# Performance work log

Hardware: AMD Instinct MI355X
Metric: run time of the kernel (lower is better)

## Reference

```python
import math
import jax, jax.numpy as jnp
from jax import lax

D_MODEL = 1024
BATCH = 16
SEQ = 256
DEPTH = 2
DEC_BATCH = 8
DEC_SEQ = 1024
PAST_LEN = 512

GRID_W = 64
N_EVEN = (DEPTH + 1) // 2
N_ODD = DEPTH // 2
EPS = 1e-6
FOURIER_GROUPS = 4
FOURIER_GROUP_W = D_MODEL // 16
FOURIER_W = FOURIER_GROUPS * FOURIER_GROUP_W
HEAD_DIM = 64
N_Q_HEADS = (D_MODEL - FOURIER_W) // HEAD_DIM
N_KV_HEADS = N_Q_HEADS // 3
GQA_GROUP = N_Q_HEADS // N_KV_HEADS
Q_W = N_Q_HEADS * HEAD_DIM
KV_W = N_KV_HEADS * HEAD_DIM
EVEN_IN = FOURIER_W + Q_W + 2 * KV_W
EVEN_MIX = FOURIER_W + Q_W
Q_BLOCK = 128
ROPE_THETA = 10000.0
AX_PAIRS = HEAD_DIM // 4
CONV_W = 4
LRU_W = D_MODEL // 2
LRU_BLOCKS = 8
LRU_BLOCK_W = LRU_W // LRU_BLOCKS
LRU_C = 8.0
SSD_INNER = D_MODEL
SSD_HEAD_P = 64
SSD_HEADS = SSD_INNER // SSD_HEAD_P
SSD_GROUPS = 2
SSD_STATE = 64
SSD_CHUNK = 128
SSD_CONV_CH = SSD_INNER + 2 * SSD_GROUPS * SSD_STATE
ODD_IN = 2 * LRU_W + SSD_INNER + SSD_CONV_CH + 2 * SSD_HEADS
ODD_MIX = LRU_W + SSD_INNER
D_FF = -(-(8 * D_MODEL) // (3 * 256)) * 256


def rmsnorm(x, g):
    xf = x.astype(jnp.float32)
    y = xf * lax.rsqrt(jnp.mean(xf * xf, axis=-1, keepdims=True) + EPS)
    return (y * g.astype(jnp.float32)).astype(x.dtype)


def modulation(cond, w, b):
    m = jax.nn.silu(cond) @ w + b
    return [t[:, None, :] for t in jnp.split(m, 6, axis=-1)]


def centred_dwconv(x, w, b):
    y = lax.conv_general_dilated(
        x, w.astype(x.dtype)[:, None, :], window_strides=(1,),
        padding=[((CONV_W - 1) // 2, CONV_W // 2)],
        dimension_numbers=("NWC", "WIO", "NWC"), feature_group_count=x.shape[-1])
    return y + b.astype(x.dtype)


def swiglu(h, w1, w3, w2):
    return (jax.nn.silu(h @ w1) * (h @ w3)) @ w2


def fourier_mix(f):
    B, S, _ = f.shape
    fg = f.astype(jnp.float32).reshape(B, S, FOURIER_GROUPS, FOURIER_GROUP_W)
    out = jnp.fft.fft2(fg, axes=(1, 3), norm="ortho").real
    return out.reshape(B, S, FOURIER_W).astype(f.dtype)


def axial_rope_tables(S):
    rows = S // GRID_W
    row = jnp.repeat(jnp.arange(rows, dtype=jnp.float32), GRID_W)
    col = jnp.tile(jnp.arange(GRID_W, dtype=jnp.float32), rows)
    freqs = ROPE_THETA ** (-jnp.arange(AX_PAIRS, dtype=jnp.float32) / AX_PAIRS)
    ang = jnp.stack([row[:, None] * freqs, col[:, None] * freqs], axis=1)
    return jnp.cos(ang), jnp.sin(ang)


def apply_axial_rope(x, cos, sin):
    B, S, H, _ = x.shape
    xa = x.astype(jnp.float32).reshape(B, S, H, 2, 2, AX_PAIRS)
    x1, x2 = xa[..., 0, :], xa[..., 1, :]
    c = cos[None, :, None]
    s = sin[None, :, None]
    out = jnp.stack([x1 * c - x2 * s, x2 * c + x1 * s], axis=-2)
    return out.reshape(x.shape).astype(x.dtype)


def block_attention(q, k, v):
    B, S, _, _ = q.shape
    nb = S // Q_BLOCK
    qb = q.reshape(B, nb, Q_BLOCK, N_KV_HEADS, GQA_GROUP, HEAD_DIM).transpose(1, 0, 2, 3, 4, 5)
    kf = k.astype(jnp.float32)
    vf = v.astype(jnp.float32)
    scale = HEAD_DIM ** -0.5

    def one_block(qblk):
        s = jnp.einsum("bqhgd,bkhd->bhgqk", qblk.astype(jnp.float32), kf) * scale
        p = jax.nn.softmax(s, axis=-1)
        return jnp.einsum("bhgqk,bkhd->bqhgd", p, vf)

    o = lax.map(one_block, qb)
    return o.transpose(1, 0, 2, 3, 4, 5).reshape(B, S, Q_W).astype(q.dtype)


def even_mixer(h, w_in, q_norm, k_norm, w_out, ctx_kv):
    B, S, _ = h.shape
    p = h @ w_in
    f, q, k, v = jnp.split(p, [FOURIER_W, FOURIER_W + Q_W, FOURIER_W + Q_W + KV_W], axis=-1)
    fo = fourier_mix(f)
    q = rmsnorm(q.reshape(B, S, N_Q_HEADS, HEAD_DIM), q_norm)
    k = rmsnorm(k.reshape(B, S, N_KV_HEADS, HEAD_DIM), k_norm)
    v = v.reshape(B, S, N_KV_HEADS, HEAD_DIM)
    if ctx_kv is None:
        ao = block_attention(q, k, v)
        kv_out = (k, v)
    else:
        cos, sin = axial_rope_tables(S)
        q = apply_axial_rope(q, cos, sin)
        kl = apply_axial_rope(k, cos, sin)
        ck, cv = ctx_kv
        keys = jnp.concatenate([kl, ck.astype(kl.dtype)], axis=1)
        vals = jnp.concatenate([v, cv.astype(v.dtype)], axis=1)
        ao = block_attention(q, keys, vals)
        kv_out = None
    return jnp.concatenate([fo, ao], axis=-1) @ w_out, kv_out


def linear_scan(a, b, h0, reverse):
    if reverse:
        a = jnp.flip(a, axis=1)
        b = jnp.flip(b, axis=1)
    b = b.at[:, 0].add(a[:, 0] * h0)

    def combine(l, r):
        return (l[0] * r[0], r[0] * l[1] + r[1])

    _, h = lax.associative_scan(combine, (a, b), axis=1)
    final = h[:, -1]
    if reverse:
        h = jnp.flip(h, axis=1)
    return h, final


def rglru_direction(xc, wa, ba, wx, bx, lam, h0, reverse):
    B, S, _ = xc.shape
    xf = xc.astype(jnp.float32)
    xb = xf.reshape(B, S, LRU_BLOCKS, LRU_BLOCK_W)
    r = jax.nn.sigmoid(jnp.einsum("bshi,hij->bshj", xb, wa.astype(jnp.float32)).reshape(B, S, LRU_W)
                       + ba.astype(jnp.float32))
    i = jax.nn.sigmoid(jnp.einsum("bshi,hij->bshj", xb, wx.astype(jnp.float32)).reshape(B, S, LRU_W)
                       + bx.astype(jnp.float32))
    log_a = -LRU_C * r * jax.nn.softplus(-lam.astype(jnp.float32))
    a = jnp.exp(log_a)
    b = jnp.sqrt(-jnp.expm1(2.0 * log_a)) * (i * xf)
    return linear_scan(a, b, h0.astype(jnp.float32), reverse)


def ssd_direction(x, dt, A, Bm, Cm, h0, reverse):
    if reverse:
        x, dt, Bm, Cm = (jnp.flip(t, axis=1) for t in (x, dt, Bm, Cm))
    Bsz, L = x.shape[:2]
    nc = L // SSD_CHUNK
    Q = SSD_CHUNK
    G = SSD_GROUPS
    Hg = SSD_HEADS // G
    xc = x.reshape(Bsz, nc, Q, G, Hg, SSD_HEAD_P)
    dtc = dt.reshape(Bsz, nc, Q, G, Hg)
    Bc = Bm.reshape(Bsz, nc, Q, G, SSD_STATE)
    Cc = Cm.reshape(Bsz, nc, Q, G, SSD_STATE)
    acs = jnp.cumsum(dtc * A.reshape(G, Hg), axis=2)
    diff = acs[:, :, :, None] - acs[:, :, None, :]
    causal = jnp.tril(jnp.ones((Q, Q), dtype=bool))[:, :, None, None]
    decay = jnp.exp(jnp.where(causal, diff, -jnp.inf))
    cb = jnp.einsum("bcqgn,bckgn->bcqkg", Cc, Bc)
    y_diag = jnp.einsum("bcqkg,bcqkgh,bckgh,bckghp->bcqghp", cb, decay, dtc, xc)
    decay_end = jnp.exp(acs[:, :, -1:] - acs)
    states = jnp.einsum("bckgn,bckgh,bckghp->bcghpn", Bc, decay_end * dtc, xc)
    chunk_decay = jnp.exp(acs[:, :, -1])

    def step(h_prev, inp):
        st, dec = inp
        return dec[..., None, None] * h_prev + st, h_prev

    h0g = h0.reshape(Bsz, G, Hg, SSD_HEAD_P, SSD_STATE)
    h_final, h_in = lax.scan(step, h0g, (jnp.moveaxis(states, 1, 0), jnp.moveaxis(chunk_decay, 1, 0)))
    h_in = jnp.moveaxis(h_in, 0, 1)
    y_off = jnp.einsum("bcqgn,bcghpn,bcqgh->bcqghp", Cc, h_in, jnp.exp(acs))
    y = (y_diag + y_off).reshape(Bsz, L, SSD_HEADS, SSD_HEAD_P)
    if reverse:
        y = jnp.flip(y, axis=1)
    return y, h_final.reshape(Bsz, SSD_HEADS, SSD_HEAD_P, SSD_STATE)


def odd_mixer(h, w_in, conv_lru_w, conv_lru_b, lru_wa, lru_ba, lru_wx, lru_bx, lru_lambda,
              conv_ssd_w, conv_ssd_b, ssd_dt_bias, ssd_a_log, ssd_d, ssd_norm, w_out,
              lru_h0, ssd_h0):
    B, S, _ = h.shape
    f32 = jnp.float32
    p = h @ w_in
    g, xl, z, xbc, dt = jnp.split(
        p, [LRU_W, 2 * LRU_W, 2 * LRU_W + SSD_INNER, 2 * LRU_W + SSD_INNER + SSD_CONV_CH], axis=-1)
    xc = centred_dwconv(xl, conv_lru_w, conv_lru_b)
    y_f, hl_f = rglru_direction(xc, lru_wa[0], lru_ba[0], lru_wx[0], lru_bx[0], lru_lambda[0],
                                lru_h0[:, 0], False)
    y_b, hl_b = rglru_direction(xc, lru_wa[1], lru_ba[1], lru_wx[1], lru_bx[1], lru_lambda[1],
                                lru_h0[:, 1], True)
    y_lru = ((y_f + y_b) * jax.nn.gelu(g.astype(f32))).astype(h.dtype)
    xbc = jax.nn.silu(centred_dwconv(xbc, conv_ssd_w, conv_ssd_b)).astype(f32)
    xs, Bm, Cm = jnp.split(xbc, [SSD_INNER, SSD_INNER + SSD_GROUPS * SSD_STATE], axis=-1)
    xs = xs.reshape(B, S, SSD_HEADS, SSD_HEAD_P)
    Bm = Bm.reshape(B, S, SSD_GROUPS, SSD_STATE)
    Cm = Cm.reshape(B, S, SSD_GROUPS, SSD_STATE)
    dt = dt.astype(f32)
    dt_f = jax.nn.softplus(dt[..., :SSD_HEADS] + ssd_dt_bias[0].astype(f32))
    dt_b = jax.nn.softplus(dt[..., SSD_HEADS:] + ssd_dt_bias[1].astype(f32))
    A_f = -jnp.exp(ssd_a_log[0].astype(f32))
    A_b = -jnp.exp(ssd_a_log[1].astype(f32))
    ys_f, hs_f = ssd_direction(xs, dt_f, A_f, Bm, Cm, ssd_h0[:, 0].astype(f32), False)
    ys_b, hs_b = ssd_direction(xs, dt_b, A_b, Bm, Cm, ssd_h0[:, 1].astype(f32), True)
    y = ys_f + ys_b + ssd_d.astype(f32)[:, None] * xs
    y = (y.reshape(B, S, SSD_INNER) * jax.nn.silu(z.astype(f32)))
    y_ssd = rmsnorm(y, ssd_norm).astype(h.dtype)
    out = jnp.concatenate([y_lru, y_ssd], axis=-1) @ w_out
    return out, jnp.stack([hl_f, hl_b], axis=1), jnp.stack([hs_f, hs_b], axis=1)


def run_trunk(x, cond, p, ctx_k, ctx_v, ctx_lru, ctx_ssd, is_ctx):
    B = x.shape[0]
    new_k, new_v, new_lru, new_ssd = [], [], [], []
    for l in range(DEPTH):
        sm, cm, gm, sf, cf, gf = modulation(cond, p["w_ada"][l], p["b_ada"][l])
        hmix = rmsnorm(x, p["norm_mix"][l]) * (1 + cm) + sm
        j = l // 2
        if l % 2 == 0:
            kv = None if is_ctx else (ctx_k[:, j], ctx_v[:, j])
            out, kv_new = even_mixer(hmix, p["w_in_even"][j], p["q_norm"][j], p["k_norm"][j],
                                     p["w_out_even"][j], kv)
            if is_ctx:
                new_k.append(kv_new[0])
                new_v.append(kv_new[1])
        else:
            if is_ctx:
# ... rest of the reference not shown
```

## Files before the change

### kernel.hip

```cpp
#include <hip/hip_runtime.h>
#include <hip/hip_bf16.h>
#include <hip/hip_cooperative_groups.h>
#include <cstdio>
#include <cstring>
namespace cg = cooperative_groups;

typedef unsigned short u16;
using bf16x8 = __attribute__((ext_vector_type(8))) short;
using bf16x4 = __attribute__((ext_vector_type(4))) short;
using f32x4 = __attribute__((ext_vector_type(4))) float;

#define MFMA(a, b, c) __builtin_amdgcn_mfma_f32_16x16x32_bf16(a, b, c, 0, 0, 0)
#define LOG2E 1.4426950408889634f

constexpr int T_ALL = 12288;
constexpr int T_CTX = 4096;
constexpr int SMEM_BYTES = 81664;
constexpr int LDT = 72;

constexpr size_t OFF_WIE = 0;
constexpr size_t OFF_WOE = OFF_WIE + 3670016;
constexpr size_t OFF_WIO = OFF_WOE + 2097152;
constexpr size_t OFF_WOO = OFF_WIO + 7077888;
constexpr size_t OFF_W13 = OFF_WOO + 3145728;
// ... 414 lines not shown
}

struct TrDesc { const float* src; u16* dst; int lds, nvalid, ldd, mode, rowoff, k0, n0; };
__device__ __forceinline__ TrDesc tr_desc(const Params& P, int j) {
  TrDesc d; int ntn; d.mode = 0; d.rowoff = 0;
  if (j < 320) { d.src = P.in[12] + 256; d.lds = 1536; d.nvalid = 1280; d.dst = (u16*)(P.ws + OFF_WIE); d.ldd = 1024; d.rowoff = 512; ntn = 20; }
  else if ((j -= 320) < 256) { d.src = P.in[15]; d.lds = 1024; d.nvalid = 1024; d.dst = (u16*)(P.ws + OFF_WOE); d.ldd = 1024; ntn = 16; }
  else if ((j -= 256) < 864) { d.src = P.in[16]; d.lds = 3360; d.nvalid = 3360; d.dst = (u16*)(P.ws + OFF_WIO); d.ldd = 1024; ntn = 54; }
  else if ((j -= 864) < 384) { d.src = P.in[30]; d.lds = 1024; d.nvalid = 1024; d.dst = (u16*)(P.ws + OFF_WOO); d.ldd = 1536; ntn = 16; }
  else if ((j -= 384) < 2816) {
    int q = j / 704; j -= q * 704; int l = q >> 1, w3 = q & 1;
    d.src = (w3 ? P.in[32] : P.in[31]) + (size_t)l * 1024 * 2816; d.lds = 2816; d.nvalid = 2816;
    d.dst = (u16*)(P.ws + OFF_W13) + (size_t)l * 5632 * 1024; d.ldd = 1024; d.mode = 1; d.rowoff = w3 * 16; ntn = 44;
  } else {
    j -= 2816; int l = j / 704; j -= l * 704;
    d.src = P.in[33] + (size_t)l * 2816 * 1024; d.lds = 1024; d.nvalid = 1024;
    d.dst = (u16*)(P.ws + OFF_W2) + (size_t)l * 1024 * 2816; d.ldd = 2816; ntn = 16;
  }
  const int kt = j / ntn, nt = j - kt * ntn;
  d.k0 = kt * 64; d.n0 = nt * 64;
  return d;
}
__device__ __forceinline__ void tr_load(const TrDesc& d, int tid, float4 (&v)[4]) {
#pragma unroll
  for (int i = 0; i < 4; i++) {
    const int r = i * 16 + (tid >> 4), n = d.n0 + (tid & 15) * 4;
    v[i] = make_float4(0.f, 0.f, 0.f, 0.f);
    if (n < d.nvalid) v[i] = *(const float4*)(d.src + (size_t)(d.k0 + r) * d.lds + n);
  }
}
__device__ __forceinline__ void tr_emit(const TrDesc& d, int tid, const float4 (&v)[4], float* tile) {
#pragma unroll
  for (int i = 0; i < 4; i++) {
    const int r = i * 16 + (tid >> 4), c4 = (tid & 15) * 4;
    tile[r * 65 + c4] = v[i].x; tile[r * 65 + c4 + 1] = v[i].y; tile[r * 65 + c4 + 2] = v[i].z; tile[r * 65 + c4 + 3] = v[i].w;
  }
  __syncthreads();
#pragma unroll
  for (int i = 0; i < 4; i++) {
    const int n = i * 16 + (tid >> 4), k4 = (tid & 15) * 4;
    const int ng = d.n0 + n;
    const int row = d.mode ? ((ng >> 4) * 32 + (ng & 15) + d.rowoff) : (ng + d.rowoff);
    uint2 o;
    o.x = pack2(tile[(k4 + 0) * 65 + n], tile[(k4 + 1) * 65 + n]);
    o.y = pack2(tile[(k4 + 2) * 65 + n], tile[(k4 + 3) * 65 + n]);
    *(uint2*)(d.dst + (size_t)row * d.ldd + d.k0 + k4) = o;
  }
  __syncthreads();
}
__device__ __forceinline__ void phase_prep(const Params& P, char* smem, int* qsh) {
  const int tid = threadIdx.x, nb = gridDim.x, bid = blockIdx.x;
  const int lane = tid & 63, wave = tid >> 6;
  float* tile = (float*)smem;
  float* tabc = (float*)(smem + 16640);
  float* tabs = tabc + 64;
  float* sc = (float*)(smem + 20480);
  float* red = (float*)(smem + 20480 + 36864);
  {
    float* prm = (float*)(P.ws + OFF_PRM);
    const int gt = bid * 256 + tid, gs = nb * 256;
#define PCOPY(SRC, OFF, N) for (int i = gt; i < (N); i += gs) prm[(OFF) + i] = (SRC)[i];
    PCOPY(P.in[10], PRM_NORM_MIX, 2048) PCOPY(P.in[11], PRM_NORM_FFN, 2048) PCOPY(P.in[13], PRM_QN, 64) PCOPY(P.in[14], PRM_KN, 64)
    PCOPY(P.in[17], PRM_CLW, 2048) PCOPY(P.in[18], PRM_CLB, 512) PCOPY(P.in[20], PRM_LBA, 1024) PCOPY(P.in[22], PRM_LBX, 1024)
    PCOPY(P.in[23], PRM_LAM, 1024) PCOPY(P.in[24], PRM_CSW, 5120) PCOPY(P.in[25], PRM_CSB, 1280) PCOPY(P.in[26], PRM_DTB, 32)
    PCOPY(P.in[27], PRM_ALOG, 32) PCOPY(P.in[28], PRM_SSDD, 16) PCOPY(P.in[29], PRM_SNORM, 1024)
    PCOPY(P.in[19], PRM_LWA, 65536) PCOPY(P.in[21], PRM_LWX, 65536)
#undef PCOPY
  }
  bool sc_ready = false;
  constexpr int N_MOD = 384, N_FF = 64, N_TR = 6048, N_DFT = 544, N_CACHE = 512;
  constexpr int N_ALL = N_MOD + N_FF + N_TR + N_DFT + N_CACHE;
  for (int it = bid; it < N_ALL; it += nb) {
    int j = it;
    if (j < N_MOD) {
      if (!sc_ready) {
        for (int i = tid; i < 9 * 1024; i += 256) {
          int r = i >> 10, k = i & 1023;
          float c = r < 8 ? P.in[2][r * 1024 + k] : P.in[7][k];
          sc[i] = silu_f(c);
        }
        __syncthreads();
        sc_ready = true;
      }
      const int l = j / 192, n0 = (j % 192) * 32;
      const int cgp = tid & 7, kl = tid >> 3;
      float acc[9][4];
#pragma unroll
      for (int r = 0; r < 9; r++)
#pragma unroll
        for (int c = 0; c < 4; c++) acc[r][c] = 0.f;
      const float* w = P.in[8] + (size_t)l * 1024 * 6144 + n0 + cgp * 4;
#pragma unroll 4
      for (int i = 0; i < 32; i++) {
        const int k = i * 32 + kl;
        const float4 wv = *(const float4*)(w + (size_t)k * 6144);
#pragma unroll
        for (int r = 0; r < 9; r++) {
          const float s = sc[r * 1024 + k];
          acc[r][0] += s * wv.x; acc[r][1] += s * wv.y; acc[r][2] += s * wv.z; acc[r][3] += s * wv.w;
        }
      }
#pragma unroll
      for (int r = 0; r < 9; r++)
#pragma unroll
        for (int c = 0; c < 4; c++) {
          float v = acc[r][c];
          v += __shfl_xor(v, 8); v = xor16_sum(v); v = xor32_sum(v);
          acc[r][c] = v;
        }
      if (lane < 8) {
#pragma unroll
        for (int r = 0; r < 9; r++)
#pragma unroll
          for (int c = 0; c < 4; c++) red[(wave * 9 + r) * 32 + cgp * 4 + c] = acc[r][c];
      }
      __syncthreads();
      float* MOD = (float*)(P.ws + OFF_MOD);
      for (int i = tid; i < 288; i += 256) {
        int r = i >> 5, c = i & 31;
        float s = red[(0 * 9 + r) * 32 + c] + red[(1 * 9 + r) * 32 + c] + red[(2 * 9 + r) * 32 + c] + red[(3 * 9 + r) * 32 + c];
        MOD[(l * 9 + r) * 6144 + n0 + c] = s + P.in[9][l * 6144 + n0 + c];
      }
      __syncthreads();
      continue;
    }
    j -= N_MOD;
    if (j < N_FF) {
      const int g = j >> 4, kt = j & 15;
      if (tid < 64) { tabc[tid] = cospif(tid / 32.0f); tabs[tid] = sinpif(tid / 32.0f); }
      const float* src = P.in[12] + (size_t)(kt * 64) * 1536 + g * 64;
#pragma unroll
      for (int i = 0; i < 4; i++) {
        int r = i * 16 + (tid >> 4), c4 = (tid & 15) * 4;
        float4 v = *(const float4*)(src + (size_t)r * 1536 + c4);
        tile[r * 65 + c4] = v.x; tile[r * 65 + c4 + 1] = v.y; tile[r * 65 + c4 + 2] = v.z; tile[r * 65 + c4 + 3] = v.w;
      }
      __syncthreads();
      const int np = tid & 127, kh = tid >> 7;
      const int wsel = np >> 6, cp = np & 63;
      float acc[32];
#pragma unroll
      for (int i = 0; i < 32; i++) acc[i] = 0.f;
      for (int c = 0; c < 64; c++) {
        const int idx = (c * cp) & 63;
        const float coef = wsel ? tabs[idx] : tabc[idx];
#pragma unroll
        for (int i = 0; i < 32; i++) acc[i] += tile[(kh * 32 + i) * 65 + c] * coef;
      }
      u16* dst = (u16*)(P.ws + OFF_WIE) + (size_t)(g * 128 + np) * 1024 + kt * 64 + kh * 32;
#pragma unroll
      for (int i = 0; i < 4; i++) {
        uint4 o;
        o.x = pack2(acc[i * 8 + 0], acc[i * 8 + 1]); o.y = pack2(acc[i * 8 + 2], acc[i * 8 + 3]);
        o.z = pack2(acc[i * 8 + 4], acc[i * 8 + 5]); o.w = pack2(acc[i * 8 + 6], acc[i * 8 + 7]);
        *(uint4*)(dst + i * 8) = o;
      }
      __syncthreads();
      continue;
    }
    j -= N_FF;
    if (j < N_TR) continue;
    j -= N_TR;
    if (j < N_DFT) {
      if (j < 512) {
        u16* D = (u16*)(P.ws + OFF_D1K);
        const int e0 = j * 4096;
        for (int i = 0; i < 16; i++) {
          int e = e0 + i * 256 + tid;
          int sp = e >> 11, k = e & 2047;
          float v;
          if (k < 1024) { int r = (sp * k) & 1023; v = cospif(r * (1.0f / 512.0f)); }
          else { int r = (sp * (k - 1024)) & 1023; v = -sinpif(r * (1.0f / 512.0f)); }
          D[e] = f2bf(v * (1.0f / 256.0f));
        }
      } else {
        u16* D = (u16*)(P.ws + OFF_D256);
        const int e0 = (j - 512) * 4096;
        for (int i = 0; i < 16; i++) {
          int e = e0 + i * 256 + tid;
          int sp = e >> 9, k = e & 511;
          float v;
          if (k < 256) { int r = (sp * k) & 255; v = cospif(r * (1.0f / 128.0f)); }
          else { int r = (sp * (k - 256)) & 255; v = -sinpif(r * (1.0f / 128.0f)); }
          D[e] = f2bf(v * (1.0f / 128.0f));
        }
      }
      continue;
    }
    j -= N_DFT;
    {
      const bool isv = j >= 256;
      const int e0 = (isv ? j - 256 : j) * 4096;
      const float* src = isv ? P.in[4] : P.in[3];
      u16* KB = (u16*)(P.ws + OFF_KBS);
      u16* VT = (u16*)(P.ws + OFF_VTS);
      for (int i = 0; i < 16; i++) {
        int e = e0 + i * 256 + tid;
        int b = e >> 17, p = (e >> 8) & 511, h = (e >> 6) & 3, d = e & 63;
        u16 v = f2bf(src[e]);
        if (!isv) KB[((size_t)(b * 4 + h) * 1536 + 1024 + p) * 64 + d] = v;
        else VT[((size_t)(b * 4 + h) * 64 + d) * 1536 + 1024 + p] = v;
      }
    }
  }
  {
    unsigned* ctr = (unsigned*)(P.ws + OFF_BAR + 20480);
    for (;;) {
      const int k = queue_next(ctr, qsh);
      const int j0 = 2 * k;
      if (j0 >= N_TR) break;
      const TrDesc d0 = tr_desc(P, j0);
      const TrDesc d1 = tr_desc(P, j0 + 1);
      float4 v0[4], v1[4];
      tr_load(d0, tid, v0);
      tr_load(d1, tid, v1);
      tr_emit(d0, tid, v0, tile);
      tr_emit(d1, tid, v1, tile);
    }
  }
}

__device__ __forceinline__ void phase_norm(const Params& P, int l, int which) {
  const int tid = threadIdx.x, lane = tid & 63, wave = tid >> 6;
  const float* MOD = (const float*)(P.ws + OFF_MOD);
  const float* gvec = PRM(P, (which ? PRM_NORM_FFN : PRM_NORM_MIX) + l * 1024);
  u16* H = (u16*)(P.ws + OFF_H);
  const int nwaves = gridDim.x * 4;
  const int rpw = (T_ALL + nwaves - 1) / nwaves;
  const int r0 = (blockIdx.x * 4 + wave) * rpw;
  const int r1 = min(r0 + rpw, T_ALL);
  constexpr int NR = 3;
  const int osh = (which ? 3 : 0) * 1024, osc = (which ? 4 : 1) * 1024;
  float4 gm[4], sh[4];
  int cached = -1;
  for (int t0 = r0; t0 < r1; t0 += NR) {
    float4 v[NR][4];
#pragma unroll
    for (int r = 0; r < NR; r++) {
      const int t = min(t0 + r, r1 - 1);
      const float* x = (l == 0 && which == 0) ? xin(P, t) : P.out + (size_t)t * 1024;
#pragma unroll
      for (int j = 0; j < 4; j++) v[r][j] = *(const float4*)(x + j * 256 + lane * 4);
    }
    float ss[NR];
#pragma unroll
    for (int r = 0; r < NR; r++) {
      float a = 0.f;
#pragma unroll
      for (int j = 0; j < 4; j++) a += v[r][j].x * v[r][j].x + v[r][j].y * v[r][j].y + v[r][j].z * v[r][j].z + v[r][j].w * v[r][j].w;
      ss[r] = a;
    }
#pragma unroll
    for (int o = 32; o >= 1; o >>= 1) {
#pragma unroll
      for (int r = 0; r < NR; r++) ss[r] += __shfl_xor(ss[r], o);
    }
#pragma unroll
    for (int r = 0; r < NR; r++) {
      const int t = t0 + r;
      if (t >= r1) continue;
      const int cr = cond_row(t);
      if (cr != cached) {
        cached = cr;
        const float* mb = MOD + (size_t)(l * 9 + cr) * 6144;
#pragma unroll
        for (int j = 0; j < 4; j++) {
          const int c = j * 256 + lane * 4;
          const float4 g = *(const float4*)(gvec + c);
          const float4 cm = *(const float4*)(mb + osc + c);
          sh[j] = *(const float4*)(mb + osh + c);
          gm[j] = make_float4(g.x * (1.f + cm.x), g.y * (1.f + cm.y), g.z * (1.f + cm.z), g.w * (1.f + cm.w));
        }
      }
      const float rs = rsqrtf(ss[r] * (1.0f / 1024.0f) + 1e-6f);
#pragma unroll
      for (int j = 0; j < 4; j++) {
        const int c = j * 256 + lane * 4;
        uint2 o;
        o.x = pack2(v[r][j].x * rs * gm[j].x + sh[j].x, v[r][j].y * rs * gm[j].y + sh[j].y);
        o.y = pack2(v[r][j].z * rs * gm[j].z + sh[j].z, v[r][j].w * rs * gm[j].w + sh[j].w);
        *(uint2*)(H + (size_t)t * 1024 + c) = o;
      }
    }
  }
}

__device__ __forceinline__ void phase_gemm_in_even(const Params& P, char* smem) {
  const int tid = threadIdx.x, lane = tid & 63, wave = tid >> 6;
  const int wm = wave >> 1, wn = wave & 1, fr = lane & 15, fq = lane >> 4;
  const u16* A = (const u16*)(P.ws + OFF_H);
  const u16* W = (const u16*)(P.ws + OFF_WIE);
  constexpr int MT = 48, NT = 14;
  for (TileIter ti(MT * NT); ti.cur < ti.end; ti.cur += ti.step) {
    int mtile, ntile;
    tile_coords(ti.cur, MT, NT, mtile, ntile);
    const int m0 = mtile * 256, n0 = ntile * 128;
    f32x4 acc[8][4];
    const bool swap = (ntile >= 4 && ntile < 12);
    if (swap) gemm_mainloop<true, 8>(A + (size_t)m0 * 1024, 1024, W + (size_t)n0 * 1024, 1024, 1024, (u16*)smem, acc);
    else gemm_mainloop<false, 8>(A + (size_t)m0 * 1024, 1024, W + (size_t)n0 * 1024, 1024, 1024, (u16*)smem, acc);
    const bool smp = m0 >= T_CTX;
    int fr_e = fr, fq_e = fq;
    asm volatile("" : "+v"(fr_e), "+v"(fq_e));
    if (ntile < 4) {
      const int g = ntile;
      u16* YT; int S, seq, sbase;
      if (smp) { YT = (u16*)(P.ws + OFF_YTS); S = 1024; seq = (m0 - T_CTX) >> 10; sbase = (m0 - T_CTX) & 1023; }
      else { YT = (u16*)(P.ws + OFF_YTC); S = 256; seq = m0 >> 8; sbase = m0 & 255; }
      u16* base = YT + (size_t)seq * 256 * 2 * S;
#pragma unroll
      for (int mt = 0; mt < 8; mt++)
#pragma unroll
        for (int nt = 0; nt < 4; nt++) {
          const int s = sbase + wm * 128 + mt * 16 + fq_e * 4;
          const int cp = nt * 16 + fr_e;
          uint2 o;
          o.x = pack2(acc[mt][nt][0], acc[mt][nt][1]);
          o.y = pack2(acc[mt][nt][2], acc[mt][nt][3]);
          *(uint2*)(base + (size_t)(g * 64 + cp) * 2 * S + wn * S + s) = o;
        }
    } else if (ntile < 12) {
      const bool isq = ntile < 10;
      const int hcol = n0 + wn * 64 - (isq ? 512 : 1280);
      const int head = hcol >> 6;
      const float* gn = PRM(P, isq ? PRM_QN : PRM_KN);
#pragma unroll
      for (int mt = 0; mt < 8; mt++) {
        __builtin_amdgcn_sched_barrier(0);
        const int t = m0 + wm * 128 + mt * 16 + fr_e;
        float ss = 0.f;
#pragma unroll
        for (int nt = 0; nt < 4; nt++)
#pragma unroll
          for (int r = 0; r < 4; r++) ss += acc[mt][nt][r] * acc[mt][nt][r];
        ss = xor16_sum(ss);
        ss = xor32_sum(ss);
        const float rs = rsqrtf(ss * (1.0f / 64.0f) + 1e-6f);
#pragma unroll
        for (int nt = 0; nt < 4; nt++) {
          const float4 g4 = *(const float4*)(gn + nt * 16 + fq_e * 4);
          acc[mt][nt][0] *= rs * g4.x; acc[mt][nt][1] *= rs * g4.y; acc[mt][nt][2] *= rs * g4.z; acc[mt][nt][3] *= rs * g4.w;
        }
        if (!smp && !isq) {
          float* nk = P.out + 12582912 + (size_t)t * 256 + head * 64;
#pragma unroll
          for (int nt = 0; nt < 4; nt++)
            *(float4*)(nk + nt * 16 + fq_e * 4) = make_float4(acc[mt][nt][0], acc[mt][nt][1], acc[mt][nt][2], acc[mt][nt][3]);
        }
        if (smp) {
          const int s = (t - T_CTX) & 1023;
          const float prow = (float)(s >> 6), pcol = (float)(s & 63);
#pragma unroll
          for (int r = 0; r < 4; r++) {
            const float fre = exp2f(-(float)(fq_e * 4 + r) * (13.287712379549449f / 16.0f));
            const float a0 = prow * fre, a1 = pcol * fre;
            const float c0 = __cosf(a0), s0 = __sinf(a0), c1 = __cosf(a1), s1 = __sinf(a1);
            const float x1 = acc[mt][0][r], x2 = acc[mt][1][r];
            acc[mt][0][r] = x1 * c0 - x2 * s0; acc[mt][1][r] = x2 * c0 + x1 * s0;
            const float y1 = acc[mt][2][r], y2 = acc[mt][3][r];
            acc[mt][2][r] = y1 * c1 - y2 * s1; acc[mt][3][r] = y2 * c1 + y1 * s1;
          }
        }
        if (isq) {
          const float qs = 0.125f * LOG2E;
          u16* q = (u16*)(P.ws + OFF_QB) + (size_t)t * 768 + head * 64;
#pragma unroll
          for (int nt = 0; nt < 4; nt++) {
            uint2 o;
            o.x = pack2(acc[mt][nt][0] * qs, acc[mt][nt][1] * qs);
            o.y = pack2(acc[mt][nt][2] * qs, acc[mt][nt][3] * qs);
            *(uint2*)(q + nt * 16 + fq_e * 4) = o;
          }
        } else {
          u16* kb;
          if (smp) { int sq = (t - T_CTX) >> 10, key = (t - T_CTX) & 1023; kb = (u16*)(P.ws + OFF_KBS) + ((size_t)(sq * 4 + head) * 1536 + key) * 64; }
          else { int sq = t >> 8, key = t & 255; kb = (u16*)(P.ws + OFF_KBC) + ((size_t)(sq * 4 + head) * 256 + key) * 64; }
#pragma unroll
          for (int nt = 0; nt < 4; nt++) {
            uint2 o;
            o.x = pack2(acc[mt][nt][0], acc[mt][nt][1]);
            o.y = pack2(acc[mt][nt][2], acc[mt][nt][3]);
            *(uint2*)(kb + nt * 16 + fq_e * 4) = o;
          }
        }
      }
    } else {
      const int head = (n0 + wn * 64 - 1536) >> 6;
#pragma unroll
      for (int mt = 0; mt < 8; mt++) {
        const int t = m0 + wm * 128 + mt * 16 + fq_e * 4;
#pragma unroll
        for (int nt = 0; nt < 4; nt++) {
          const int d = nt * 16 + fr_e;
          uint2 o;
          o.x = pack2(acc[mt][nt][0], acc[mt][nt][1]);
          o.y = pack2(acc[mt][nt][2], acc[mt][nt][3]);
          if (smp) {
            int sq = (t - T_CTX) >> 10, key = (t - T_CTX) & 1023;
            *(uint2*)((u16*)(P.ws + OFF_VTS) + ((size_t)(sq * 4 + head) * 64 + d) * 1536 + key) = o;
          } else {
            int sq = t >> 8, key = t & 255;
            *(uint2*)((u16*)(P.ws + OFF_VTC) + ((size_t)(sq * 4 + head) * 64 + d) * 256 + key) = o;
            float* nv = P.out + 13631488 + (size_t)t * 256 + head * 64 + d;
#pragma unroll
            for (int r = 0; r < 4; r++) nv[(size_t)r * 256] = acc[mt][nt][r];
          }
        }
      }
    }
  }
}

__device__ __forceinline__ void phase_gemm_resid(const Params& P, char* smem, const u16* A, int lda, const u16* W, int K,
                                 int l, int gate_idx, bool from_x) {
  const int tid = threadIdx.x, lane = tid & 63, wave = tid >> 6;
  const int wm = wave >> 1, wn = wave & 1, fr = lane & 15, fq = lane >> 4;
  const float* MOD = (const float*)(P.ws + OFF_MOD);
  constexpr int MT = 64, NT = 8;
  for (TileIter ti(MT * NT); ti.cur < ti.end; ti.cur += ti.step) {
    int mtile, ntile;
    tile_coords(ti.cur, MT, NT, mtile, ntile);
    const int m0 = mtile * 192, n0 = ntile * 128;
    f32x4 acc[6][4];
    gemm_mainloop<true, 6>(A + (size_t)m0 * lda, lda, W + (size_t)n0 * K, K, K, (u16*)smem, acc);
#pragma unroll
    for (int mt = 0; mt < 6; mt++) {
      const int t = m0 + wm * 96 + mt * 16 + fr;
      const float* gp = MOD + (size_t)(l * 9 + cond_row(t)) * 6144 + gate_idx * 1024;
      const float* bp = from_x ? xin(P, t) : P.out + (size_t)t * 1024;
      float* op = P.out + (size_t)t * 1024;
#pragma unroll
      for (int nt = 0; nt < 4; nt++) {
        const int n = n0 + wn * 64 + nt * 16 + fq * 4;
        const float4 g = *(const float4*)(gp + n);
        const float4 b = *(const float4*)(bp + n);
        float4 o;
        o.x = b.x + g.x * acc[mt][nt][0]; o.y = b.y + g.y * acc[mt][nt][1];
        o.z = b.z + g.z * acc[mt][nt][2]; o.w = b.w + g.w * acc[mt][nt][3];
        *(float4*)(op + n) = o;
      }
    }
  }
}

template <int MTW>
__device__ __forceinline__ void ffn_up_tile(const u16* A, const u16* W, u16* U, char* smem, int m0, int n0) {
  const int tid = threadIdx.x, lane = tid & 63, wave = tid >> 6;
  const int wm = wave >> 1, wn = wave & 1, fr = lane & 15, fq = lane >> 4;
  f32x4 acc[MTW][4];
  gemm_mainloop<true, MTW>(A + (size_t)m0 * 1024, 1024, W + (size_t)n0 * 1024, 1024, 1024, (u16*)smem, acc);
#pragma unroll
  for (int mt = 0; mt < MTW; mt++) {
    const int t = m0 + wm * (16 * MTW) + mt * 16 + fr;
#pragma unroll
    for (int np = 0; np < 2; np++) {
      const int f = ((n0 + wn * 64) >> 1) + np * 16 + fq * 4;
      float r[4];
#pragma unroll
      for (int q = 0; q < 4; q++) r[q] = silu_f(acc[mt][np * 2][q]) * acc[mt][np * 2 + 1][q];
      uint2 o;
      o.x = pack2(r[0], r[1]); o.y = pack2(r[2], r[3]);
      *(uint2*)(U + (size_t)t * 2816 + f) = o;
    }
  }
}

__device__ __forceinline__ void phase_gemm_ffn_up(const Params& P, char* smem, int l) {
  const u16* A = (const u16*)(P.ws + OFF_H);
  const u16* W = (const u16*)(P.ws + OFF_W13) + (size_t)l * 5632 * 1024;
  u16* U = (u16*)(P.ws + OFF_R1);
  constexpr int MT = 48, NT = 44;
  constexpr int NFULL = 2048;
  for (TileIter ti(NFULL); ti.cur < ti.end; ti.cur += ti.step) {
    int mtile, ntile;
    tile_coords(ti.cur, MT, NT, mtile, ntile);
    ffn_up_tile<8>(A, W, U, smem, mtile * 256, ntile * 128);
  }
  for (TileIter ti((MT * NT - NFULL) * 4); ti.cur < ti.end; ti.cur += ti.step) {
    int mtile, ntile;
    tile_coords(NFULL + (ti.cur >> 2), MT, NT, mtile, ntile);
    ffn_up_tile<2>(A, W, U, smem, mtile * 256 + (ti.cur & 3) * 64, ntile * 128);
  }
}

__device__ __forceinline__ void phase_gemm_in_odd(const Params& P, char* smem) {
  const int tid = threadIdx.x, lane = tid & 63, wave = tid >> 6;
  const int wm = wave >> 1, wn = wave & 1, fr = lane & 15, fq = lane >> 4;
  const u16* A = (const u16*)(P.ws + OFF_H);
  const u16* W = (const u16*)(P.ws + OFF_WIO);
  u16* PO = (u16*)(P.ws + OFF_R1);
  float* DT = (float*)(P.ws + OFF_DT);
  constexpr int MT = 48, NT = 27;
  u16* stg = (u16*)smem + wave * (128 * 72);
  for (TileIter ti(MT * NT); ti.cur < ti.end; ti.cur += ti.step) {
    int mtile, ntile;
    tile_coords(ti.cur, MT, NT, mtile, ntile);
    const int m0 = mtile * 256, n0 = ntile * 128;
    f32x4 acc[8][4];
    gemm_mainloop<true>(A + (size_t)m0 * 1024, 1024, W + (size_t)n0 * 1024, 1024, 1024, (u16*)smem, acc);
#pragma unroll
    for (int mt = 0; mt < 8; mt++) {
#pragma unroll
      for (int nt = 0; nt < 4; nt++) {
        uint2 o;
        o.x = pack2(acc[mt][nt][0], acc[mt][nt][1]);
        o.y = pack2(acc[mt][nt][2], acc[mt][nt][3]);
        *(uint2*)(stg + (mt * 16 + fr) * 72 + nt * 16 + fq * 4) = o;
        const int n = n0 + wn * 64 + nt * 16 + fq * 4;
        if (n >= 3328 && n < 3360) {
          const int t = m0 + wm * 128 + mt * 16 + fr;
          *(float4*)(DT + (size_t)t * 32 + (n - 3328)) = make_float4(acc[mt][nt][0], acc[mt][nt][1], acc[mt][nt][2], acc[mt][nt][3]);
        }
      }
    }
    {
      const int rr = lane >> 3, cc = (lane & 7) * 8;
      u16* dst = PO + (size_t)(m0 + wm * 128 + rr) * 3456 + n0 + wn * 64 + cc;
#pragma unroll
      for (int i = 0; i < 16; i++) {
        const u32x4 v = *(const u32x4*)(stg + (i * 8 + rr) * 72 + cc);
        *(u32x4*)(dst + (size_t)(i * 8) * 3456) = v;
      }
    }
    __syncthreads();
  }
}

__device__ __forceinline__ void fourier_tile(const Params& P, int item, char* smem) {
  const int tid = threadIdx.x, lane = tid & 63, wave = tid >> 6;
  const int wm = wave >> 1, wn = wave & 1, fr = lane & 15, fq = lane >> 4;
  const u16 *D, *YT; int S, tb, mtile, ntile;
  if (item < 128) {
    int seq = item >> 4, r = item & 15; mtile = r >> 1; ntile = r & 1; S = 1024; tb = T_CTX + seq * 1024;
    D = (const u16*)(P.ws + OFF_D1K); YT = (const u16*)(P.ws + OFF_YTS) + (size_t)seq * 256 * 2048;
  } else {
    item -= 128; int seq = item >> 2, r = item & 3; mtile = r >> 1; ntile = r & 1; S = 256; tb = seq * 256;
    D = (const u16*)(P.ws + OFF_D256); YT = (const u16*)(P.ws + OFF_YTC) + (size_t)seq * 256 * 512;
  }
  f32x4 acc[4][4];
  const int K = 2 * S;
  gemm_mainloop<true, 4>(D + (size_t)(mtile * 128) * K, K, YT + (size_t)(ntile * 128) * K, K, K, (u16*)smem, acc);
  u16* MIX = (u16*)(P.ws + OFF_H);
#pragma unroll
  for (int mt = 0; mt < 4; mt++) {
    const int t = tb + mtile * 128 + wm * 64 + mt * 16 + fr;
#pragma unroll
    for (int nt = 0; nt < 4; nt++) {
      const int n = ntile * 128 + wn * 64 + nt * 16 + fq * 4;
      uint2 o;
      o.x = pack2(acc[mt][nt][0], acc[mt][nt][1]);
      o.y = pack2(acc[mt][nt][2], acc[mt][nt][3]);
      *(uint2*)(MIX + (size_t)t * 1024 + n) = o;
    }
  }
}

__device__ __forceinline__ void attn_item(const Params& P, int item, char* smem) {
  const int tid = threadIdx.x, lane = tid & 63, wave = tid >> 6;
  const int fr = lane & 15, fq = lane >> 4;
  bool smp; int seq, head, qb;
  if (item < 768) { smp = true; seq = item / 96; int r = item % 96; head = r >> 3; qb = r & 7; }
  else { item -= 768; smp = false; seq = item / 24; int r = item % 24; head = r >> 1; qb = r & 1; }
  const int nkeys = smp ? 1536 : 256;
  const int tb = smp ? T_CTX + seq * 1024 : seq * 256;
  const int kvh = head / 3;
  const u16* Kp = (const u16*)(P.ws + (smp ? OFF_KBS : OFF_KBC)) + (size_t)((seq * 4 + kvh) * nkeys) * 64;
  const u16* Vp = (const u16*)(P.ws + (smp ? OFF_VTS : OFF_VTC)) + (size_t)((seq * 4 + kvh) * 64) * nkeys;
  const u16* QB = (const u16*)(P.ws + OFF_QB);
  u16* sK = (u16*)smem;
  u16* sV = sK + 2 * 64 * LDT;
  bf16x8 qf[2][2];
  const int qrow0 = tb + qb * 128 + wave * 32;
#pragma unroll
  for (int qt = 0; qt < 2; qt++)
#pragma unroll
    for (int kk = 0; kk < 2; kk++)
      qf[qt][kk] = *(const bf16x8*)(QB + (size_t)(qrow0 + qt * 16 + fr) * 768 + head * 64 + kk * 32 + fq * 8);
  f32x4 ot[2][4];
#pragma unroll
  for (int a = 0; a < 2; a++)
#pragma unroll
    for (int b = 0; b < 4; b++) ot[a][b] = f32x4{0.f, 0.f, 0.f, 0.f};
  float mrun[2] = {-INFINITY, -INFINITY}, lrun[2] = {0.f, 0.f};
  const int lrow = tid >> 3, lcol = (tid & 7) * 8;
  uint4 rk[2], rv[2];
#pragma unroll
  for (int i = 0; i < 2; i++) {
    rk[i] = *(const uint4*)(Kp + (size_t)(lrow + i * 32) * 64 + lcol);
    rv[i] = *(const uint4*)(Vp + (size_t)(lrow + i * 32) * nkeys + lcol);
  }
#pragma unroll
  for (int i = 0; i < 2; i++) {
    *(uint4*)(sK + (lrow + i * 32) * LDT + lcol) = rk[i];
    *(uint4*)(sV + (lrow + i * 32) * LDT + lcol) = rv[i];
  }
  __syncthreads();
  const int nkt = nkeys >> 6;
  for (int kt = 0; kt < nkt; kt++) {
    const int cur = kt & 1;
    const bool more = kt + 1 < nkt;
    if (more) {
      const int key0 = (kt + 1) * 64;
#pragma unroll
      for (int i = 0; i < 2; i++) {
        rk[i] = *(const uint4*)(Kp + (size_t)(key0 + lrow + i * 32) * 64 + lcol);
        rv[i] = *(const uint4*)(Vp + (size_t)(lrow + i * 32) * nkeys + key0 + lcol);
      }
    }
    const u16* cK = sK + cur * 64 * LDT;
    const u16* cV = sV + cur * 64 * LDT;
    f32x4 st[2][4];
#pragma unroll
    for (int k16 = 0; k16 < 4; k16++) {
      const bf16x8 kf0 = *(const bf16x8*)(cK + (k16 * 16 + fr) * LDT + fq * 8);
      const bf16x8 kf1 = *(const bf16x8*)(cK + (k16 * 16 + fr) * LDT + 32 + fq * 8);
#pragma unroll
      for (int qt = 0; qt < 2; qt++) {
        f32x4 z = f32x4{0.f, 0.f, 0.f, 0.f};
        z = MFMA(kf0, qf[qt][0], z);
        st[qt][k16] = MFMA(kf1, qf[qt][1], z);
      }
    }
    bf16x8 pf[2][2];
#pragma unroll
    for (int qt = 0; qt < 2; qt++) {
      float mx = st[qt][0][0];
#pragma unroll
      for (int k16 = 0; k16 < 4; k16++)
#pragma unroll
        for (int r = 0; r < 4; r++) mx = fmaxf(mx, st[qt][k16][r]);
      mx = xor16_max(mx);
      mx = xor32_max(mx);
      if (!__all(mx - mrun[qt] <= 8.0f)) {
        const float mnew = fmaxf(mrun[qt], mx);
        const float alpha = fexp2(mrun[qt] - mnew);
        mrun[qt] = mnew;
        lrun[qt] *= alpha;
#pragma unroll
        for (int dt = 0; dt < 4; dt++)
#pragma unroll
          for (int r = 0; r < 4; r++) ot[qt][dt][r] *= alpha;
      }
      const float mcur = mrun[qt];
      float ps = 0.f;
#pragma unroll
      for (int k16 = 0; k16 < 4; k16++)
#pragma unroll
        for (int r = 0; r < 4; r++) {
          const float p = fexp2(st[qt][k16][r] - mcur);
          st[qt][k16][r] = p;
          ps += p;
        }
      lrun[qt] += ps;
#pragma unroll
      for (int a = 0; a < 2; a++) {
        union { bf16x8 v; unsigned u[4]; } pk;
        pk.u[0] = pack2(st[qt][2 * a][0], st[qt][2 * a][1]);
        pk.u[1] = pack2(st[qt][2 * a][2], st[qt][2 * a][3]);
        pk.u[2] = pack2(st[qt][2 * a + 1][0], st[qt][2 * a + 1][1]);
        pk.u[3] = pack2(st[qt][2 * a + 1][2], st[qt][2 * a + 1][3]);
        pf[qt][a] = pk.v;
      }
    }
#pragma unroll
    for (int a = 0; a < 2; a++)
#pragma unroll
      for (int dt = 0; dt < 4; dt++) {
        union { bf16x8 v; uint2 h[2]; } vf;
        vf.h[0] = *(const uint2*)(cV + (dt * 16 + fr) * LDT + a * 32 + fq * 4);
        vf.h[1] = *(const uint2*)(cV + (dt * 16 + fr) * LDT + a * 32 + 16 + fq * 4);
#pragma unroll
        for (int qt = 0; qt < 2; qt++) ot[qt][dt] = MFMA(vf.v, pf[qt][a], ot[qt][dt]);
      }
    if (more) {
      u16* dK = sK + (cur ^ 1) * 64 * LDT;
      u16* dV = sV + (cur ^ 1) * 64 * LDT;
#pragma unroll
      for (int i = 0; i < 2; i++) {
        *(uint4*)(dK + (lrow + i * 32) * LDT + lcol) = rk[i];
        *(uint4*)(dV + (lrow + i * 32) * LDT + lcol) = rv[i];
      }
    }
    __syncthreads();
  }
  u16* MIX = (u16*)(P.ws + OFF_H);
#pragma unroll
  for (int qt = 0; qt < 2; qt++) {
    float l = lrun[qt];
    l = xor16_sum(l);
    l = xor32_sum(l);
    const float inv = __builtin_amdgcn_rcpf(l);
    const int t = qrow0 + qt * 16 + fr;
#pragma unroll
    for (int dt = 0; dt < 4; dt++) {
      uint2 o;
      o.x = pack2(ot[qt][dt][0] * inv, ot[qt][dt][1] * inv);
      o.y = pack2(ot[qt][dt][2] * inv, ot[qt][dt][3] * inv);
      *(uint2*)(MIX + (size_t)t * 1024 + 256 + head * 64 + dt * 16 + fq * 4) = o;
    }
  }
}

__device__ __forceinline__ void phase_even_mix(const Params& P, char* smem, int* qsh, const int rep) {
  unsigned* ctr = (unsigned*)(P.ws + OFF_Q + rep * 512);
  for (;;) {
    const int it = queue_next(ctr, qsh);
    if (it >= 1344) break;
    if (it < 128) fourier_tile(P, it, smem);
    else if (it < 896) attn_item(P, it - 128, smem);
    else if (it < 960) fourier_tile(P, it - 896 + 128, smem);
    else attn_item(P, it - 960 + 768, smem);
  }
}

__device__ __forceinline__ void ssd_conv8(const u16* __restrict__ PO, int col, const float* __restrict__ cw,
                                          const float* __restrict__ cb, int ch, int tg0, int lo, int hi,
                                          float (&o)[4][8]) {
  uint4 v[7];
#pragma unroll
  for (int r = 0; r < 7; r++) {
    const int t = tg0 - 1 + r;
    v[r] = make_uint4(0u, 0u, 0u, 0u);
    if (t >= lo && t < hi) v[r] = *(const uint4*)(PO + (size_t)t * 3456 + col);
  }
  float w[4][8], b[8];
#pragma unroll
  for (int j = 0; j < 4; j++) {
    const float4 w0 = *(const float4*)(cw + j * 1280 + ch);
    const float4 w1 = *(const float4*)(cw + j * 1280 + ch + 4);
    w[j][0] = w0.x; w[j][1] = w0.y; w[j][2] = w0.z; w[j][3] = w0.w;
    w[j][4] = w1.x; w[j][5] = w1.y; w[j][6] = w1.z; w[j][7] = w1.w;
  }
  {
    const float4 b0 = *(const float4*)(cb + ch);
    const float4 b1 = *(const float4*)(cb + ch + 4);
    b[0] = b0.x; b[1] = b0.y; b[2] = b0.z; b[3] = b0.w; b[4] = b1.x; b[5] = b1.y; b[6] = b1.z; b[7] = b1.w;
  }
#pragma unroll
  for (int tok = 0; tok < 4; tok++)
#pragma unroll
    for (int e = 0; e < 8; e++) o[tok][e] = b[e];
#pragma unroll
  for (int r = 0; r < 7; r++) {
    const unsigned uu[4] = {v[r].x, v[r].y, v[r].z, v[r].w};
#pragma unroll
    for (int e = 0; e < 8; e++) {
      const float x = __uint_as_float((e & 1) ? (uu[e >> 1] & 0xffff0000u) : (uu[e >> 1] << 16));
#pragma unroll
      for (int tok = 0; tok < 4; tok++) {
        const int j = r - tok;
        if (j >= 0 && j < 4) o[tok][e] += w[j][e] * x;
      }
    }
  }
#pragma unroll
  for (int tok = 0; tok < 4; tok++)
#pragma unroll
    for (int e = 0; e < 8; e++) o[tok][e] = silu_f(o[tok][e]);
}


__device__ __forceinline__ void phase_odd_conv(const Params& P) {
  const u16* PO = (const u16*)(P.ws + OFF_R1);
  u16* XC = (u16*)(P.ws + OFF_H);
  const float* cw = PRM(P, PRM_CSW);
  const float* cb = PRM(P, PRM_CSB);
  constexpr int NRUN = T_ALL / 16;
// ... 640 lines not shown
```

Measured before the change: 1.269 ms.

## Stage GEMM epilogues through LDS for coalesced 16-byte global stores

Writes the GEMM accumulator fragments into per-wave LDS staging buffers and then stores them to global memory as contiguous 16-byte rows. This is done for the even input-projection epilogue (Fourier transposed output, Q/K, transposed V), the residual-gated output GEMM, and the FFN up-projection. The aim is to replace many scattered 8-byte strided stores with coalesced wide ones. It adds LDS traffic and extra __syncthreads per tile, and it reuses the mainloop shared memory, so correctness depends on barrier placement.

Result: faster. 1.242 ms (-2.1%).

```diff
diff --git a/kernel.hip b/kernel.hip
--- a/kernel.hip
+++ b/kernel.hip
@@ -740,23 +740,32 @@
     const bool smp = m0 >= T_CTX;
     int fr_e = fr, fq_e = fq;
     asm volatile("" : "+v"(fr_e), "+v"(fq_e));
+    u16* stg = (u16*)smem + wave * (128 * 72);
     if (ntile < 4) {
       const int g = ntile;
       u16* YT; int S, seq, sbase;
       if (smp) { YT = (u16*)(P.ws + OFF_YTS); S = 1024; seq = (m0 - T_CTX) >> 10; sbase = (m0 - T_CTX) & 1023; }
       else { YT = (u16*)(P.ws + OFF_YTC); S = 256; seq = m0 >> 8; sbase = m0 & 255; }
       u16* base = YT + (size_t)seq * 256 * 2 * S;
+      u16* stgT = (u16*)smem + wave * (64 * 136);
 #pragma unroll
       for (int mt = 0; mt < 8; mt++)
 #pragma unroll
         for (int nt = 0; nt < 4; nt++) {
-          const int s = sbase + wm * 128 + mt * 16 + fq_e * 4;
-          const int cp = nt * 16 + fr_e;
           uint2 o;
           o.x = pack2(acc[mt][nt][0], acc[mt][nt][1]);
           o.y = pack2(acc[mt][nt][2], acc[mt][nt][3]);
-          *(uint2*)(base + (size_t)(g * 64 + cp) * 2 * S + wn * S + s) = o;
-        }
+          *(uint2*)(stgT + (nt * 16 + fr_e) * 136 + mt * 16 + fq_e * 4) = o;
+        }
+      {
+        const int rr = lane >> 4, cc = (lane & 15) * 8;
+        u16* dst = base + (size_t)(g * 64 + rr) * 2 * S + wn * S + sbase + wm * 128 + cc;
+#pragma unroll
+        for (int i = 0; i < 16; i++) {
+          const u32x4 v = *(const u32x4*)(stgT + (i * 4 + rr) * 136 + cc);
+          *(u32x4*)(dst + (size_t)(i * 4) * 2 * S) = v;
+        }
+      }
     } else if (ntile < 12) {
       const bool isq = ntile < 10;
       const int hcol = n0 + wn * 64 - (isq ? 512 : 1280);
@@ -799,31 +808,35 @@
             acc[mt][2][r] = y1 * c1 - y2 * s1; acc[mt][3][r] = y2 * c1 + y1 * s1;
           }
         }
-        if (isq) {
-          const float qs = 0.125f * LOG2E;
-          u16* q = (u16*)(P.ws + OFF_QB) + (size_t)t * 768 + head * 64;
+        {
+          const float qs = isq ? 0.125f * LOG2E : 1.0f;
 #pragma unroll
           for (int nt = 0; nt < 4; nt++) {
             uint2 o;
             o.x = pack2(acc[mt][nt][0] * qs, acc[mt][nt][1] * qs);
             o.y = pack2(acc[mt][nt][2] * qs, acc[mt][nt][3] * qs);
-            *(uint2*)(q + nt * 16 + fq_e * 4) = o;
+            *(uint2*)(stg + (mt * 16 + fr_e) * 72 + nt * 16 + fq_e * 4) = o;
           }
-        } else {
-          u16* kb;
-          if (smp) { int sq = (t - T_CTX) >> 10, key = (t - T_CTX) & 1023; kb = (u16*)(P.ws + OFF_KBS) + ((size_t)(sq * 4 + head) * 1536 + key) * 64; }
-          else { int sq = t >> 8, key = t & 255; kb = (u16*)(P.ws + OFF_KBC) + ((size_t)(sq * 4 + head) * 256 + key) * 64; }
-#pragma unroll
-          for (int nt = 0; nt < 4; nt++) {
-            uint2 o;
-            o.x = pack2(acc[mt][nt][0], acc[mt][nt][1]);
-            o.y = pack2(acc[mt][nt][2], acc[mt][nt][3]);
-            *(uint2*)(kb + nt * 16 + fq_e * 4) = o;
-          }
+        }
+      }
+      {
+        const int rr = lane >> 3, cc = (lane & 7) * 8;
+        const int tr0 = m0 + wm * 128;
+        u16* dst;
+        size_t rstride;
+        if (isq) { dst = (u16*)(P.ws + OFF_QB) + (size_t)tr0 * 768 + head * 64; rstride = 768; }
+        else if (smp) { const int sq = (tr0 - T_CTX) >> 10, key = (tr0 - T_CTX) & 1023; dst = (u16*)(P.ws + OFF_KBS) + ((size_t)(sq * 4 + head) * 1536 + key) * 64; rstride = 64; }
+        else { const int sq = tr0 >> 8, key = tr0 & 255; dst = (u16*)(P.ws + OFF_KBC) + ((size_t)(sq * 4 + head) * 256 + key) * 64; rstride = 64; }
+        dst += (size_t)rr * rstride + cc;
+#pragma unroll
+        for (int i = 0; i < 16; i++) {
+          const u32x4 v = *(const u32x4*)(stg + (i * 8 + rr) * 72 + cc);
+          *(u32x4*)(dst + (size_t)(i * 8) * rstride) = v;
         }
       }
     } else {
       const int head = (n0 + wn * 64 - 1536) >> 6;
+      u16* stgT = (u16*)smem + wave * (64 * 136);
 #pragma unroll
       for (int mt = 0; mt < 8; mt++) {
         const int t = m0 + wm * 128 + mt * 16 + fq_e * 4;
@@ -833,19 +846,29 @@
           uint2 o;
           o.x = pack2(acc[mt][nt][0], acc[mt][nt][1]);
           o.y = pack2(acc[mt][nt][2], acc[mt][nt][3]);
-          if (smp) {
-            int sq = (t - T_CTX) >> 10, key = (t - T_CTX) & 1023;
-            *(uint2*)((u16*)(P.ws + OFF_VTS) + ((size_t)(sq * 4 + head) * 64 + d) * 1536 + key) = o;
-          } else {
-            int sq = t >> 8, key = t & 255;
-            *(uint2*)((u16*)(P.ws + OFF_VTC) + ((size_t)(sq * 4 + head) * 64 + d) * 256 + key) = o;
+          *(uint2*)(stgT + d * 136 + mt * 16 + fq_e * 4) = o;
+          if (!smp) {
             float* nv = P.out + 13631488 + (size_t)t * 256 + head * 64 + d;
 #pragma unroll
             for (int r = 0; r < 4; r++) nv[(size_t)r * 256] = acc[mt][nt][r];
           }
         }
       }
-    }
+      {
+        const int rr = lane >> 4, cc = (lane & 15) * 8;
+        const int tr0 = m0 + wm * 128;
+        u16* dst; size_t rstride;
+        if (smp) { const int sq = (tr0 - T_CTX) >> 10, key = (tr0 - T_CTX) & 1023; dst = (u16*)(P.ws + OFF_VTS) + ((size_t)(sq * 4 + head) * 64) * 1536 + key; rstride = 1536; }
+        else { const int sq = tr0 >> 8, key = tr0 & 255; dst = (u16*)(P.ws + OFF_VTC) + ((size_t)(sq * 4 + head) * 64) * 256 + key; rstride = 256; }
+        dst += (size_t)rr * rstride + cc;
+#pragma unroll
+        for (int i = 0; i < 16; i++) {
+          const u32x4 v = *(const u32x4*)(stgT + (i * 4 + rr) * 136 + cc);
+          *(u32x4*)(dst + (size_t)(i * 4) * rstride) = v;
+        }
+      }
+    }
+    __syncthreads();
   }
 }
 
@@ -855,6 +878,7 @@
   const int wm = wave >> 1, wn = wave & 1, fr = lane & 15, fq = lane >> 4;
   const float* MOD = (const float*)(P.ws + OFF_MOD);
   constexpr int MT = 64, NT = 8;
+  float* stg = (float*)smem + wave * (48 * 68);
   for (TileIter ti(MT * NT); ti.cur < ti.end; ti.cur += ti.step) {
     int mtile, ntile;
     tile_coords(ti.cur, MT, NT, mtile, ntile);
@@ -862,22 +886,28 @@
     f32x4 acc[6][4];
     gemm_mainloop<true, 6>(A + (size_t)m0 * lda, lda, W + (size_t)n0 * K, K, K, (u16*)smem, acc);
 #pragma unroll
-    for (int mt = 0; mt < 6; mt++) {
-      const int t = m0 + wm * 96 + mt * 16 + fr;
-      const float* gp = MOD + (size_t)(l * 9 + cond_row(t)) * 6144 + gate_idx * 1024;
-      const float* bp = from_x ? xin(P, t) : P.out + (size_t)t * 1024;
-      float* op = P.out + (size_t)t * 1024;
-#pragma unroll
-      for (int nt = 0; nt < 4; nt++) {
-        const int n = n0 + wn * 64 + nt * 16 + fq * 4;
-        const float4 g = *(const float4*)(gp + n);
-        const float4 b = *(const float4*)(bp + n);
+    for (int h = 0; h < 2; h++) {
+#pragma unroll
+      for (int mt = 0; mt < 3; mt++)
+#pragma unroll
+        for (int nt = 0; nt < 4; nt++)
+          *(f32x4*)(stg + (mt * 16 + fr) * 68 + nt * 16 + fq * 4) = acc[h * 3 + mt][nt];
+      const int rr = lane >> 4, c4 = (lane & 15) * 4;
+      const int n = n0 + wn * 64 + c4;
+#pragma unroll
+      for (int i = 0; i < 12; i++) {
+        const int row = i * 4 + rr;
+        const int t = m0 + wm * 96 + h * 48 + row;
+        const float4 a4 = *(const float4*)(stg + row * 68 + c4);
+        const float4 g = *(const float4*)(MOD + (size_t)(l * 9 + cond_row(t)) * 6144 + gate_idx * 1024 + n);
+        const float* bp = from_x ? xin(P, t) : P.out + (size_t)t * 1024;
+        const float4 bsv = *(const float4*)(bp + n);
         float4 o;
-        o.x = b.x + g.x * acc[mt][nt][0]; o.y = b.y + g.y * acc[mt][nt][1];
-        o.z = b.z + g.z * acc[mt][nt][2]; o.w = b.w + g.w * acc[mt][nt][3];
-        *(float4*)(op + n) = o;
-      }
-    }
+        o.x = bsv.x + g.x * a4.x; o.y = bsv.y + g.y * a4.y; o.z = bsv.z + g.z * a4.z; o.w = bsv.w + g.w * a4.w;
+        *(float4*)(P.out + (size_t)t * 1024 + n) = o;
+      }
+    }
+    __syncthreads();
   }
 }
 
@@ -887,20 +917,32 @@
   const int wm = wave >> 1, wn = wave & 1, fr = lane & 15, fq = lane >> 4;
   f32x4 acc[MTW][4];
   gemm_mainloop<true, MTW>(A + (size_t)m0 * 1024, 1024, W + (size_t)n0 * 1024, 1024, 1024, (u16*)smem, acc);
+  constexpr int R = 16 * MTW;
+  u16* stg = (u16*)smem + wm * (R * 72);
 #pragma unroll
   for (int mt = 0; mt < MTW; mt++) {
-    const int t = m0 + wm * (16 * MTW) + mt * 16 + fr;
 #pragma unroll
     for (int np = 0; np < 2; np++) {
-      const int f = ((n0 + wn * 64) >> 1) + np * 16 + fq * 4;
       float r[4];
 #pragma unroll
       for (int q = 0; q < 4; q++) r[q] = silu_f(acc[mt][np * 2][q]) * acc[mt][np * 2 + 1][q];
       uint2 o;
       o.x = pack2(r[0], r[1]); o.y = pack2(r[2], r[3]);
-      *(uint2*)(U + (size_t)t * 2816 + f) = o;
-    }
-  }
+      *(uint2*)(stg + (mt * 16 + fr) * 72 + wn * 32 + np * 16 + fq * 4) = o;
+    }
+  }
+  __syncthreads();
+  {
+    const int rr = lane >> 3, cc = (lane & 7) * 8;
+    const int row0 = wn * (R / 2) + rr;
+    u16* dst = U + (size_t)(m0 + wm * R + row0) * 2816 + (n0 >> 1) + cc;
+#pragma unroll
+    for (int i = 0; i < MTW; i++) {
+      const u32x4 v = *(const u32x4*)(stg + (row0 + i * 8) * 72 + cc);
+      *(u32x4*)(dst + (size_t)(i * 8) * 2816) = v;
+    }
+  }
+  __syncthreads();
 }
 
 __device__ __forceinline__ void phase_gemm_ffn_up(const Params& P, char* smem, int l) {
```
